# Kernel tuning notes

Measured on AMD Instinct MI355X. Metric: run time of the kernel, lower is better.

## Reference

```python
"""Hybrid decoder trunk (YOCO-style dual path): mLSTM self-decoder layers, then MoBA block-sparse cross-decoder layers.

Layers 0..N_A-1: x += mLSTM(RMSNorm(x)); x += ConvFFN(RMSNorm(x)).
After layer N_A-1 (including its ConvFFN), one shared K/V (QK-normed, partial-rotary K, per-block key means)
is computed from the residual stream and reused by every later layer.
Layers N_A..DEPTH-1: x += MoBA(own Q, shared K/V); x += ConvFFN(RMSNorm(x)).
Input x: (BATCH, SEQ, D_MODEL) float32. Output: (BATCH, SEQ, D_MODEL).
"""
import jax, jax.numpy as jnp
from jax import lax

D_MODEL = 1024
BATCH = 1
SEQ = 16384
DEPTH = 4

N_A = DEPTH // 2
N_B = DEPTH - N_A
M_HEADS = 4
M_DQK = 128
M_DV = D_MODEL // M_HEADS
M_CHUNK = 64
M_SPLITS = [M_HEADS * M_DQK, 2 * M_HEADS * M_DQK, 2 * M_HEADS * M_DQK + M_HEADS * M_DV,
            2 * M_HEADS * M_DQK + 2 * M_HEADS * M_DV, 2 * M_HEADS * M_DQK + 2 * M_HEADS * M_DV + M_HEADS]
M_IN = 2 * M_HEADS * M_DQK + 2 * M_HEADS * M_DV + 2 * M_HEADS
A_HEADS = 8
A_DH = D_MODEL // A_HEADS
ROT_DIM = A_DH // 4
ROPE_THETA = 500000.0
MOBA_BLOCK = 256
MOBA_TOPK = 3
Q_BLOCK = 128
D_FF = 2816
CONV_W = 3
EPS = 1e-6


def rmsnorm(x, g):
    xf = x.astype(jnp.float32)
    y = xf * lax.rsqrt(jnp.mean(xf * xf, axis=-1, keepdims=True) + EPS)
    return (y * g.astype(jnp.float32)).astype(x.dtype)


def rope_tables(s_len):
    pos = jnp.arange(s_len, dtype=jnp.float32)
    inv = ROPE_THETA ** (-jnp.arange(0, ROT_DIM, 2, dtype=jnp.float32) / ROT_DIM)
    ang = pos[:, None] * inv[None, :]
    return jnp.cos(ang), jnp.sin(ang)


def apply_partial_rope(t, cos, sin):
    half = ROT_DIM // 2
    t1, t2, rest = t[..., :half], t[..., half:ROT_DIM], t[..., ROT_DIM:]
    c = cos[None, :, None, :].astype(t.dtype)
    s = sin[None, :, None, :].astype(t.dtype)
    return jnp.concatenate([t1 * c - t2 * s, t2 * c + t1 * s, rest], axis=-1)


def mlstm_chunkwise(q, k, v, i_pre, f_pre):
    b_, s_, h_, dk = q.shape
    nc = s_ // M_CHUNK

    def to_chunks(t):
        t = t.astype(jnp.float32).reshape((b_, nc, M_CHUNK, h_) + t.shape[3:])
        return jnp.moveaxis(jnp.moveaxis(t, 1, 0), 3, 2)

    qc, kc, vc = to_chunks(q), to_chunks(k), to_chunks(v)
    ic = to_chunks(i_pre)
    lfc = to_chunks(jax.nn.log_sigmoid(f_pre.astype(jnp.float32)))
    tri = jnp.tril(jnp.ones((M_CHUNK, M_CHUNK), dtype=bool))

    def step(carry, inp):
        c_st, n_st, m_st = carry
        qb, kb, vb, ib, lfb = inp
        bcum = jnp.cumsum(lfb, axis=-1)
        dmat = jnp.where(tri, bcum[..., :, None] - bcum[..., None, :] + ib[..., None, :], -jnp.inf)
        inter = bcum + m_st[..., None]
        m_t = jnp.maximum(inter, jnp.max(dmat, axis=-1))
        w_inter = jnp.exp(inter - m_t)
        s = jnp.einsum('bhtd,bhsd->bhts', qb, kb) * jnp.exp(dmat - m_t[..., None])
        num = w_inter[..., None] * jnp.einsum('bhtd,bhde->bhte', qb, c_st) + jnp.einsum('bhts,bhse->bhte', s, vb)
        den = w_inter * jnp.einsum('bhtd,bhd->bht', qb, n_st) + jnp.sum(s, axis=-1)
        h = num / jnp.maximum(jnp.abs(den), jnp.exp(-m_t))[..., None]
        b_last = bcum[..., -1]
        g = b_last[..., None] - bcum + ib
        m_new = jnp.maximum(b_last + m_st, jnp.max(g, axis=-1))
        decay = jnp.exp(b_last + m_st - m_new)
        wk = jnp.exp(g - m_new[..., None])[..., None] * kb
        c_new = decay[..., None, None] * c_st + jnp.einsum('bhsd,bhse->bhde', wk, vb)
        n_new = decay[..., None] * n_st + jnp.sum(wk, axis=-2)
        return (c_new, n_new, m_new), h

    dv = v.shape[-1]
    init = (jnp.zeros((b_, h_, dk, dv), jnp.float32), jnp.zeros((b_, h_, dk), jnp.float32),
            jnp.zeros((b_, h_), jnp.float32))
    _, hs = lax.scan(step, init, (qc, kc, vc, ic, lfc))
    return jnp.transpose(hs, (1, 0, 3, 2, 4)).reshape(b_, s_, h_, dv)


def mlstm_mixer(x, norm_g, w_in, b_gates, h_norm_g, w_out):
    b_, s_, _ = x.shape
    u = rmsnorm(x, norm_g) @ w_in
    q, k, v, o, gi, gf = jnp.split(u, M_SPLITS, axis=-1)
    q = q.reshape(b_, s_, M_HEADS, M_DQK) * (M_DQK ** -0.5)
    k = k.reshape(b_, s_, M_HEADS, M_DQK)
    v = v.reshape(b_, s_, M_HEADS, M_DV)
    i_pre = gi.astype(jnp.float32) + b_gates[0]
    f_pre = gf.astype(jnp.float32) + b_gates[1]
    h = mlstm_chunkwise(q, k, v, i_pre, f_pre)
    h = rmsnorm(h, h_norm_g.reshape(M_HEADS, M_DV)).reshape(b_, s_, M_HEADS * M_DV)
    h = h * jax.nn.sigmoid(o.astype(jnp.float32))
    return h.astype(x.dtype) @ w_out


def conv_ffn(x, norm_g, w_up, conv_w, conv_b, w_down):
    s_ = x.shape[1]
    u = rmsnorm(x, norm_g) @ w_up
    up = jnp.pad(u, ((0, 0), (CONV_W - 1, 0), (0, 0)))
    c = conv_b + up[:, 0:s_] * conv_w[0]
    for j in range(1, CONV_W):
        c = c + up[:, j:j + s_] * conv_w[j]
    val, gate = jnp.split(c, 2, axis=-1)
    return (jax.nn.silu(gate) * val) @ w_down


def shared_kv(x, norm_g, w_kv, k_norm_g, cos, sin):
    b_, s_, _ = x.shape
    kv = rmsnorm(x, norm_g) @ w_kv
    k, v = jnp.split(kv, 2, axis=-1)
    k = apply_partial_rope(rmsnorm(k.reshape(b_, s_, A_HEADS, A_DH), k_norm_g), cos, sin)
    v = v.reshape(b_, s_, A_HEADS, A_DH)
    nb = -(-s_ // MOBA_BLOCK)
    pad = nb * MOBA_BLOCK - s_
    k = jnp.pad(k, ((0, 0), (0, pad), (0, 0), (0, 0)))
    v = jnp.pad(v, ((0, 0), (0, pad), (0, 0), (0, 0)))
    kb = k.reshape(b_, nb, MOBA_BLOCK, A_HEADS, A_DH).transpose(0, 3, 1, 2, 4)
    vb = v.reshape(b_, nb, MOBA_BLOCK, A_HEADS, A_DH).transpose(0, 3, 1, 2, 4)
    kmean = jnp.mean(kb.astype(jnp.float32), axis=3).astype(kb.dtype)
    return kb, vb, kmean


def moba_mixer(x, norm_g, w_q, q_norm_g, w_o, kb, vb, kmean, cos, sin):
    b_, s_, _ = x.shape
    q = (rmsnorm(x, norm_g) @ w_q).reshape(b_, s_, A_HEADS, A_DH)
    q = apply_partial_rope(rmsnorm(q, q_norm_g), cos, sin) * (A_DH ** -0.5)
    q = q.transpose(0, 2, 1, 3)
    nb = kb.shape[2]
    n_topk = min(MOBA_TOPK, nb)
    bidx = jnp.arange(b_)[:, None, None, None]
    hidx = jnp.arange(A_HEADS)[None, :, None, None]
    n_sel = n_topk * MOBA_BLOCK

    def attend_block(qi):
        start = qi * Q_BLOCK
        cur = start // MOBA_BLOCK
        qb = lax.dynamic_slice_in_dim(q, start, Q_BLOCK, axis=2)
        gate = jnp.einsum('bhqd,bhnd->bhqn', qb, kmean).astype(jnp.float32)
        gate = jnp.where(jnp.arange(nb) < cur, gate, -jnp.inf)
        _, sel = lax.top_k(gate, n_topk)
        sel_valid = jnp.arange(n_topk) < cur
        kg = kb[bidx, hidx, sel]
        vg = vb[bidx, hidx, sel]
        l_sel = jnp.einsum('bhqd,bhqjkd->bhqjk', qb, kg).astype(jnp.float32)
        l_sel = jnp.where(sel_valid[:, None], l_sel, -jnp.inf).reshape(b_, A_HEADS, Q_BLOCK, n_sel)
        ko = lax.dynamic_index_in_dim(kb, cur, axis=2, keepdims=False)
        vo = lax.dynamic_index_in_dim(vb, cur, axis=2, keepdims=False)
        l_own = jnp.einsum('bhqd,bhkd->bhqk', qb, ko).astype(jnp.float32)
        qpos = start + jnp.arange(Q_BLOCK)
        kpos = cur * MOBA_BLOCK + jnp.arange(MOBA_BLOCK)
        l_own = jnp.where(kpos[None, :] <= qpos[:, None], l_own, -jnp.inf)
        p = jax.nn.softmax(jnp.concatenate([l_sel, l_own], axis=-1), axis=-1).astype(vb.dtype)
        p_sel = p[..., :n_sel].reshape(b_, A_HEADS, Q_BLOCK, n_topk, MOBA_BLOCK)
        p_own = p[..., n_sel:]
        return jnp.einsum('bhqjk,bhqjkd->bhqd', p_sel, vg) + jnp.einsum('bhqk,bhkd->bhqd', p_own, vo)

    o = lax.map(attend_block, jnp.arange(s_ // Q_BLOCK))
    o = o.transpose(1, 0, 3, 2, 4).reshape(b_, s_, A_HEADS * A_DH)
    return o @ w_o


def setup_inputs(seed: int = 0) -> dict:
    key = jax.random.key(seed)
    ks = jax.random.split(key, 20)
    f32 = jnp.float32

    def w(k, shape, fan_in, scale=1.0):
        return jax.random.normal(k, shape, f32) * (scale * fan_in ** -0.5)

    def gain(k, shape):
        return 1.0 + 0.05 * jax.random.normal(k, shape, f32)

    res_scale = (2 * DEPTH) ** -0.5
    gate_base = jnp.stack([jnp.zeros((M_HEADS,), f32), jnp.linspace(3.0, 6.0, M_HEADS, dtype=f32)])
    return {
        'x': jax.random.normal(ks[0], (BATCH, SEQ, D_MODEL), f32),
        'a_norm': gain(ks[1], (N_A, D_MODEL)),
        'a_w_in': w(ks[2], (N_A, D_MODEL, M_IN), D_MODEL),
        'a_b_gates': gate_base[None] + 0.1 * jax.random.normal(ks[3], (N_A, 2, M_HEADS), f32),
        'a_h_norm': gain(ks[4], (N_A, M_HEADS * M_DV)),
        'a_w_out': w(ks[5], (N_A, D_MODEL, D_MODEL), D_MODEL, res_scale),
        'kv_norm': gain(ks[6], (D_MODEL,)),
        'w_kv': w(ks[7], (D_MODEL, 2 * D_MODEL), D_MODEL),
        'k_norm': gain(ks[8], (A_DH,)),
        'b_norm': gain(ks[9], (N_B, D_MODEL)),
        'b_w_q': w(ks[10], (N_B, D_MODEL, D_MODEL), D_MODEL),
        'b_q_norm': gain(ks[11], (N_B, A_DH)),
        'b_w_o': w(ks[12], (N_B, D_MODEL, D_MODEL), D_MODEL, res_scale),
        'f_norm': gain(ks[13], (DEPTH, D_MODEL)),
        'f_w_up': w(ks[14], (DEPTH, D_MODEL, 2 * D_FF), D_MODEL),
        'f_conv_w': w(ks[15], (DEPTH, CONV_W, 2 * D_FF), CONV_W),
        'f_conv_b': 0.02 * jax.random.normal(ks[16], (DEPTH, 2 * D_FF), f32),
        'f_w_down': w(ks[17], (DEPTH, D_FF, D_MODEL), D_FF, res_scale),
    }


def reference(x, a_norm, a_w_in, a_b_gates, a_h_norm, a_w_out, kv_norm, w_kv, k_norm,
              b_norm, b_w_q, b_q_norm, b_w_o, f_norm, f_w_up, f_conv_w, f_conv_b, f_w_down):
    cos, sin = rope_tables(x.shape[1])
    h = x
    kb = vb = kmean = None
    for l in range(DEPTH):
        if l < N_A:
            h = h + mlstm_mixer(h, a_norm[l], a_w_in[l], a_b_gates[l], a_h_norm[l], a_w_out[l])
        else:
            j = l - N_A
            h = h + moba_mixer(h, b_norm[j], b_w_q[j], b_q_norm[j], b_w_o[j], kb, vb, kmean, cos, sin)
        h = h + conv_ffn(h, f_norm[l], f_w_up[l], f_conv_w[l], f_conv_b[l], f_w_down[l])
        if l == N_A - 1:
            kb, vb, kmean = shared_kv(h, kv_norm, w_kv, k_norm, cos, sin)
    return h
```

## Files before the change

kernel.hip:

```cpp
#include <hip/hip_runtime.h>
#include <cstdio>
#include <cstdint>

#define MIXERS 2
#define DUP 0
#define REPS(k) ((DUP) == (k) ? 2 : 1)
#ifndef PROBE
#define PROBE 0
#endif

namespace pg8 {
#define PG8_LAS __attribute__((address_space(3)))
typedef unsigned short bf16_t;
typedef short bf16x8 __attribute__((ext_vector_type(8)));
typedef float f32x4 __attribute__((ext_vector_type(4)));
typedef unsigned u32x4 __attribute__((ext_vector_type(4)));
typedef unsigned u32x2 __attribute__((ext_vector_type(2)));
constexpr int BM = 256, BK = 64, HALF = 128, HTB = HALF * BK * 2, STAGE_BYTES = 8 * HTB, NXCD = 8, WGM = 8;

__host__ __device__ __forceinline__ int lds_byte(int r, int c) { const int st = (r >> 4) * 2 + (c >> 5), rr = r & 15, cc = c & 31, ob = rr * 64 + cc * 2; return st * 1024 + (ob ^ (((ob >> 9) & 1) << 5)); }
__host__ __device__ __forceinline__ void stage_rc(int b, int& R, int& C) { const int st = b / 1024, sb = b % 1024, swz = sb ^ (((sb >> 9) & 1) << 5); R = (st >> 1) * 16 + swz / 64; C = (st & 1) * 32 + (swz % 64) / 2; }
__host__ __device__ __forceinline__ int perm32(int rho) { const int n = rho >> 4, i = rho & 15; return 8 * (i >> 2) + 4 * n + (i & 3); }

struct Unit { int pm, pn; };
struct Gemm { const bf16_t* A; const bf16_t* Bt; int M, N, K, a_rows; };

struct StaticOrder {
    int nM, nN, nwg, G, c;
    __host__ __device__ void init(int M, int N, int G_, int c_) { nM = M / BM; nN = N / BM; nwg = nM * nN; G = G_; c = c_; }
    __host__ __device__ bool next(int i, Unit& u) const {
        const long L = (long)i * G + c; if (L >= nwg) return false;
        int wgid = (int)L; { const int q = nwg / NXCD, r = nwg % NXCD, xcd = wgid % NXCD, off = wgid / NXCD; wgid = (xcd < r ? xcd * (q + 1) : r * (q + 1) + (xcd - r) * q) + off; }
        const int nig = WGM * nN, gid = wgid / nig, fm = gid * WGM, gsz = (nM - fm) < WGM ? (nM - fm) : WGM;
        u.pm = fm + ((wgid % nig) % gsz); u.pn = (wgid % nig) / gsz; return true;
    }
    __device__ __forceinline__ void a_ready(const Unit&) const {}
    __device__ __forceinline__ void done(const Unit&) const {}
};

__device__ __forceinline__ float sh_idx(float v, int src) { return __builtin_bit_cast(float, __builtin_amdgcn_ds_bpermute(src << 2, __builtin_bit_cast(int, v))); }
__device__ __forceinline__ float sh_xor(float v, int o, int lane) { return sh_idx(v, lane ^ o); }
template <int CTRL, int ROWMASK = 0xf> __device__ __forceinline__ float dpp_add(float v) { return v + __builtin_bit_cast(float, __builtin_amdgcn_update_dpp(0, __builtin_bit_cast(int, v), CTRL, ROWMASK, 0xf, true)); }
__device__ __forceinline__ float half_sum_hi(float v) { v = dpp_add<0xB1>(v); v = dpp_add<0x4E>(v); v = dpp_add<0x141>(v); v = dpp_add<0x140>(v); return dpp_add<0x142, 0xA>(v); }
__device__ __forceinline__ float oct_sum(float v) { v = dpp_add<0xB1>(v); v = dpp_add<0x4E>(v); return dpp_add<0x141>(v); }
__device__ __forceinline__ unsigned cvt_pk_bf16(float lo, float hi) { unsigned r; asm volatile("v_cvt_pk_bf16_f32 %0, %1, %2" : "=v"(r) : "v"(lo), "v"(hi)); return r; }
__device__ __forceinline__ float rstd4(const float* ss4, int row) { const f32x4 p = *(const f32x4*)(ss4 + (size_t)row * 4); return rsqrtf(((p[0] + p[1]) + (p[2] + p[3])) * (1.0f / 1024.0f) + 1e-6f); }
#define EPI_BAR() do { asm volatile("s_waitcnt lgkmcnt(0)" ::: "memory"); __builtin_amdgcn_s_barrier(); asm volatile("" ::: "memory"); } while (0)

constexpr int TT = 16384, DD = 1024;
constexpr float NEPS = 1e-6f;

struct EpiRes {
    static constexpr bool PERM = true;
    bf16_t* hb; float* ss; float* fout;
    __device__ __forceinline__ void operator()(f32x4 (&acc)[2][2][4][2], const Unit& u, int wr, int wc, int fr_, int fq_, PG8_LAS unsigned char* el, int wid, int lane_) const {
        int ln_ = lane_; asm volatile("" : "+v"(ln_)); const int lane = ln_, fr = ln_ & 15, fq = ln_ >> 4; (void)fr_; (void)fq_;
        u32x4 pre[2][4][2];
#pragma unroll
        for (int ai = 0; ai < 2; ++ai)
#pragma unroll
            for (int m = 0; m < 4; ++m)
#pragma unroll
                for (int bj = 0; bj < 2; ++bj) pre[ai][m][bj] = *(const u32x4*)(hb + (size_t)(u.pm * BM + ai * HALF + wr * 64 + m * 16 + fr) * DD + u.pn * BM + bj * HALF + wc * 32 + 8 * fq);
#pragma unroll
        for (int ai = 0; ai < 2; ++ai)
#pragma unroll
            for (int m = 0; m < 4; ++m) {
                const int row = u.pm * BM + ai * HALF + wr * 64 + m * 16 + fr; float s = 0.f;
#pragma unroll
                for (int bj = 0; bj < 2; ++bj) {
                    const size_t off = (size_t)row * DD + u.pn * BM + bj * HALF + wc * 32 + 8 * fq;
                    const u32x4 p = pre[ai][m][bj];
                    f32x4 v0 = acc[ai][bj][m][0], v1 = acc[ai][bj][m][1];
                    v0[0] += __builtin_bit_cast(float, p[0] << 16); v0[1] += __builtin_bit_cast(float, p[0] & 0xffff0000u); v0[2] += __builtin_bit_cast(float, p[1] << 16); v0[3] += __builtin_bit_cast(float, p[1] & 0xffff0000u);
                    v1[0] += __builtin_bit_cast(float, p[2] << 16); v1[1] += __builtin_bit_cast(float, p[2] & 0xffff0000u); v1[2] += __builtin_bit_cast(float, p[3] << 16); v1[3] += __builtin_bit_cast(float, p[3] & 0xffff0000u);
                    if (fout) { *(f32x4*)(fout + off) = v0; *(f32x4*)(fout + off + 4) = v1; }
                    u32x4 w; w.x = cvt_pk_bf16(v0[0], v0[1]); w.y = cvt_pk_bf16(v0[2], v0[3]); w.z = cvt_pk_bf16(v1[0], v1[1]); w.w = cvt_pk_bf16(v1[2], v1[3]);
                    *(u32x4*)(hb + off) = w;
                    s += (v0[0] * v0[0] + v0[1] * v0[1]) + (v0[2] * v0[2] + v0[3] * v0[3]) + (v1[0] * v1[0] + v1[1] * v1[1]) + (v1[2] * v1[2] + v1[3] * v1[3]);
                }
                s += sh_xor(s, 16, lane); s += sh_xor(s, 32, lane);
                if (fq == 0) ((PG8_LAS float*)el)[(ai * HALF + wr * 64 + m * 16 + fr) * 4 + wc] = s;
            }
        EPI_BAR();
        { const int tid2 = wid * 64 + lane;
          if (ss && tid2 < 256) { const f32x4 p = *(const PG8_LAS f32x4*)((PG8_LAS float*)el + tid2 * 4); ss[(size_t)(u.pm * BM + tid2) * 4 + u.pn] = (p[0] + p[1]) + (p[2] + p[3]); } }
        EPI_BAR();
    }
};

struct EpiConv {
    static constexpr bool PERM = true;
    bf16_t* act; const float* ss; const float* cw; const float* cb;
    static __device__ __forceinline__ float ror1(float v) { return __builtin_bit_cast(float, __builtin_amdgcn_update_dpp(0, __builtin_bit_cast(int, v), 0x121, 0xf, 0xf, false)); }
    static __device__ __forceinline__ float ror2(float v) { return __builtin_bit_cast(float, __builtin_amdgcn_update_dpp(0, __builtin_bit_cast(int, v), 0x122, 0xf, 0xf, false)); }
    __device__ __forceinline__ void operator()(f32x4 (&acc)[2][2][4][2], const Unit& u, int wr, int wc, int fr_, int fq_, PG8_LAS unsigned char* el, int wid, int lane_) const {
        int ln_ = lane_; asm volatile("" : "+v"(ln_)); const int lane = ln_, fr = ln_ & 15, fq = ln_ >> 4; (void)lane; (void)fr_; (void)fq_;
        const int t0 = u.pm * 254 - 2;
        const int cl = wc * 32 + 8 * fq;
        float rs[2][4]; f32x4 cp[2][2][4];
#pragma unroll
        for (int ai = 0; ai < 2; ++ai)
#pragma unroll
            for (int m = 0; m < 4; ++m) { const int t = t0 + ai * HALF + wr * 64 + m * 16 + fr; rs[ai][m] = (t >= 0 && t < TT) ? rstd4(ss, t) : 0.f; }
#pragma unroll
        for (int n = 0; n < 2; ++n)
#pragma unroll
            for (int bj = 0; bj < 2; ++bj) { const int scol = (bj ? 2816 : 0) + u.pn * HALF + cl + 4 * n;
                cp[n][bj][0] = *(const f32x4*)(cw + scol); cp[n][bj][1] = *(const f32x4*)(cw + 5632 + scol); cp[n][bj][2] = *(const f32x4*)(cw + 2 * 5632 + scol); cp[n][bj][3] = *(const f32x4*)(cb + scol); }
#pragma unroll
        for (int ai = 0; ai < 2; ++ai)
#pragma unroll
            for (int m = 0; m < 4; ++m)
#pragma unroll
                for (int bj = 0; bj < 2; ++bj)
#pragma unroll
                    for (int n = 0; n < 2; ++n) acc[ai][bj][m][n] = acc[ai][bj][m][n] * rs[ai][m];
        PG8_LAS float* X = (PG8_LAS float*)el;
#pragma unroll
        for (int ai = 0; ai < 2; ++ai) { const int B = 2 * ai + wr;
            if (B < 3 && fr >= 14) {
#pragma unroll
                for (int bj = 0; bj < 2; ++bj)
#pragma unroll
                    for (int n = 0; n < 2; ++n) *(PG8_LAS f32x4*)(X + (B * 2 + (fr - 14)) * 256 + bj * HALF + cl + 4 * n) = acc[ai][bj][3][n];
            } }
        EPI_BAR();
// ... 795 lines not shown
        f32x16 O[2];
#pragma unroll
        for (int i = 0; i < 16; ++i) { O[0][i] = 0.f; O[1][i] = 0.f; }
#pragma unroll
        for (int kk = 0; kk < 16; ++kk) {
            const bf16x8 a0 = *(const LAS bf16x8*)(L + AP_PS + (64 * tp + r) * 528 + (16 * kk + 8 * hh) * 2), a1 = *(const LAS bf16x8*)(L + AP_PS + (64 * tp + 32 + r) * 528 + (16 * kk + 8 * hh) * 2);
            O[0] = __builtin_amdgcn_mfma_f32_32x32x16_bf16(a0, vf[kk], O[0], 0, 0, 0); O[1] = __builtin_amdgcn_mfma_f32_32x32x16_bf16(a1, vf[kk], O[1], 0, 0, 0);
        }
        const int curb = qi >> 1, nsel = curb < 3 ? curb : 3;
        if (OWN) {
            if (tid < 128) { const int t = row0 + tid; float Lo = 0.f;
#pragma unroll
                for (int w8 = 0; w8 < 8; ++w8) Lo += PSUM[w8 * 128 + tid];
                float den = Lo;
#pragma unroll
                for (int j = 0; j < 3; ++j) if (j < nsel) den += ML[((size_t)(t * 8 + h) * 3 + j) * 2 + 1];
                const float inv = 1.0f / den;
                W[tid * 4 + 0] = inv; W[tid * 4 + 1] = nsel > 0 ? inv : 0.f; W[tid * 4 + 2] = nsel > 1 ? inv : 0.f; W[tid * 4 + 3] = nsel > 2 ? inv : 0.f; }
        }
        LDS_WAIT(); __syncthreads();
        {   LAS float* OS = (LAS float*)(L + AP_PS);
#pragma unroll
            for (int q = 0; q < 2; ++q)
#pragma unroll
                for (int i = 0; i < 16; ++i) OS[(64 * tp + 32 * q + (i & 3) + 8 * (i >> 2) + 4 * hh) * 132 + 32 * dt + r] = O[q][i];
        }
        LDS_WAIT(); __syncthreads();
        {   const LAS float* OS = (const LAS float*)(L + AP_PS);
            const int rl = tid >> 2, c4 = tid & 3;
            if (!OWN) {
                const int e = (probe & 1) ? -1 : ENT[rl];
                if (e >= 0) {
                    const int te = e >> 2; bf16* dst = (te < PO_SPLIT ? PO : PO + (WS_PO2 - WS_PO) / 2 - (size_t)PO_SPLIT * 3072) + ((size_t)(te * 8 + h) * 3 + (e & 3)) * 128;
#pragma unroll
                    for (int kq = 0; kq < 4; ++kq) { const int ch = c4 + 4 * kq; const f32x4 a = *(const LAS f32x4*)(OS + rl * 132 + ch * 8), b2 = *(const LAS f32x4*)(OS + rl * 132 + ch * 8 + 4);
                        v4u w; w.x = pg8::cvt_pk_bf16(a[0], a[1]); w.y = pg8::cvt_pk_bf16(a[2], a[3]); w.z = pg8::cvt_pk_bf16(b2[0], b2[1]); w.w = pg8::cvt_pk_bf16(b2[2], b2[3]);
                        *(GAS v4u*)(dst + ch * 8) = w; }
                    if (c4 == 0) { float Ls = 0.f;
#pragma unroll
                        for (int w8 = 0; w8 < 8; ++w8) Ls += PSUM[w8 * 128 + rl];
                        float* ml = ML + ((size_t)((e >> 2) * 8 + h) * 3 + (e & 3)) * 2; ml[0] = 0.f; ml[1] = Ls; }
                }
            } else {
                const int t = row0 + rl; const f32x4 w4 = *(const LAS f32x4*)(W + rl * 4);
                const bf16* po = (t < PO_SPLIT ? PO : PO + (WS_PO2 - WS_PO) / 2 - (size_t)PO_SPLIT * 3072) + ((size_t)(t * 8 + h) * 3) * 128;
                const unsigned m0 = nsel > 0 ? 0xffffffffu : 0u, m1 = nsel > 1 ? 0xffffffffu : 0u, m2 = nsel > 2 ? 0xffffffffu : 0u;
#pragma unroll
                for (int kq = 0; kq < 4; ++kq) { const int ch = c4 + 4 * kq;
                    const f32x4 a = *(const LAS f32x4*)(OS + rl * 132 + ch * 8), b2 = *(const LAS f32x4*)(OS + rl * 132 + ch * 8 + 4);
                    v4u p0 = *(const GAS v4u*)(po + ch * 8), p1 = *(const GAS v4u*)(po + 128 + ch * 8), p2 = *(const GAS v4u*)(po + 256 + ch * 8);
                    p0 = p0 & m0; p1 = p1 & m1; p2 = p2 & m2;
                    float o8[8] = {a[0] * w4[0], a[1] * w4[0], a[2] * w4[0], a[3] * w4[0], b2[0] * w4[0], b2[1] * w4[0], b2[2] * w4[0], b2[3] * w4[0]};
#pragma unroll
                    for (int x2 = 0; x2 < 4; ++x2) {
                        o8[2 * x2] += w4[1] * __builtin_bit_cast(float, p0[x2] << 16) + w4[2] * __builtin_bit_cast(float, p1[x2] << 16) + w4[3] * __builtin_bit_cast(float, p2[x2] << 16);
                        o8[2 * x2 + 1] += w4[1] * __builtin_bit_cast(float, p0[x2] & 0xffff0000u) + w4[2] * __builtin_bit_cast(float, p1[x2] & 0xffff0000u) + w4[3] * __builtin_bit_cast(float, p2[x2] & 0xffff0000u); }
                    v4u w; w.x = pg8::cvt_pk_bf16(o8[0], o8[1]); w.y = pg8::cvt_pk_bf16(o8[2], o8[3]); w.z = pg8::cvt_pk_bf16(o8[4], o8[5]); w.w = pg8::cvt_pk_bf16(o8[6], o8[7]);
                    *(GAS v4u*)(AOUT + (size_t)(t & tmask) * 1024 + h * 128 + ch * 8) = w; }
            }
        }
        if (nxt.valid) {
#pragma unroll
            for (int j = 0; j < 4; ++j) { const int i = tid + 512 * j, rl = i >> 4, ch = i & 15; *(LAS v4u*)(Qn + rl * 272 + ch * 16) = qn[j]; }
        }
        LDS_WAIT(); __syncthreads();
        if (!nxt.valid) break;
        cur = nxt; pb ^= 1;
    }
}


struct Args { const float* in[18]; float* out; unsigned char* ws; unsigned long long ws_size; };

typedef const __attribute__((address_space(4))) Args* KArgsP;
#define KA() ({ KArgsP p_ = (KArgsP)__builtin_amdgcn_kernarg_segment_ptr(); asm volatile("" : "+s"(p_)); p_; })
#define AIN(i) ((const float*)KA()->in[i])
#define WSB ((unsigned char*)KA()->ws)
#define XIN AIN(0)
#define OUTP ((float*)KA()->out)
#define SS ((float*)(WSB + WS_SS))
#define HBP ((bf16*)(WSB + WS_HB))
#define HB ((bf16*)(WSB + WS_HB + HB_ROW0))
#define ACT ((bf16*)(WSB + WS_ACT))
enum { WK_IN = 0, WK_OUT, WK_KV, WK_Q, WK_O, WK_UP, WK_DN };
constexpr int I_IN = 16 * 96, I_SQ = 16 * 32, I_KV = 16 * 64, I_UP = 16 * 176, I_DN = 44 * 32;
#define AIN2(i) AIN(i)
#define WSB2 WSB
__device__ __forceinline__ void weight_item(int kind, int l, int r, LAS float* scr, int lane) {
    if (kind == WK_IN) { const int kb = r / 96, nb = r % 96, c0 = nb * 32;
        const float* W = AIN2(2) + (size_t)l * D * MIN_; const float* g = AIN2(1) + l * D;
        bf16* WR = (bf16*)(WSB2 + WS_WINR) + (size_t)l * 1536 * D; bf16* WTt = (bf16*)(WSB2 + WS_WINT) + (size_t)l * 1536 * D;
        if (c0 < 512) transpose_item(W, MIN_, kb * 64, c0, g, WR, D, c0, nullptr, 0, scr, lane);
        else if (c0 < 1024) transpose_item(W, MIN_, kb * 64, c0, g, WTt, D, c0 - 512, nullptr, 0, scr, lane);
        else if (c0 < 2048) transpose_item(W, MIN_, kb * 64, c0, g, WTt, D, 512 + c0 - 1024, nullptr, 0, scr, lane);
        else transpose_item(W, MIN_, kb * 64, c0, g, WR, D, 512 + c0 - 2048, nullptr, 0, scr, lane);
    } else if (kind == WK_OUT) { const int kb = r / 32, nb = r % 32;
        transpose_item(AIN2(5) + (size_t)l * D * D, D, kb * 64, nb * 32, nullptr, (bf16*)(WSB2 + WS_WOUT) + (size_t)l * D * D, D, nb * 32, nullptr, 0, scr, lane);
    } else if (kind == WK_KV) { const int kb = r / 64, nb = r % 64, c0 = nb * 32;
        if (c0 < 1024) transpose_item(AIN2(7), 2048, kb * 64, c0, AIN2(6), (bf16*)(WSB2 + WS_WK), D, c0, nullptr, 0, scr, lane);
        else transpose_item(AIN2(7), 2048, kb * 64, c0, AIN2(6), (bf16*)(WSB2 + WS_WV), D, c0 - 1024, nullptr, 0, scr, lane);
    } else if (kind == WK_Q) { const int kb = r / 32, nb = r % 32;
        transpose_item(AIN2(10) + (size_t)l * D * D, D, kb * 64, nb * 32, AIN2(9) + l * D, (bf16*)(WSB2 + WS_WQ) + (size_t)l * D * D, D, nb * 32, nullptr, 0, scr, lane);
    } else if (kind == WK_O) { const int kb = r / 32, nb = r % 32;
        transpose_item(AIN2(12) + (size_t)l * D * D, D, kb * 64, nb * 32, nullptr, (bf16*)(WSB2 + WS_WO) + (size_t)l * D * D, D, nb * 32, nullptr, 0, scr, lane);
    } else if (kind == WK_UP) { const int kb = r / 176, nb = r % 176, c0 = nb * 32;
        const int bj = c0 >= FF, cp = c0 - bj * FF, d0 = (cp / 128) * 256 + bj * 128 + (cp % 128);
        transpose_item(AIN2(14) + (size_t)l * D * FF2, FF2, kb * 64, c0, AIN2(13) + l * D, (bf16*)(WSB2 + WS_WUP) + (size_t)l * FF2 * D, D, d0, nullptr, 0, scr, lane);
    } else { const int kb = r / 32, nb = r % 32;
        transpose_item(AIN2(17) + (size_t)l * FF * D, D, kb * 64, nb * 32, nullptr, (bf16*)(WSB2 + WS_WDN) + (size_t)l * D * FF, FF, nb * 32, nullptr, 0, scr, lane); }
}
__device__ __forceinline__ void weight_set(int set, int widx, int nw, LAS float* scr, int lane) {
    if (set == 0) {
        for (int it = widx; it < I_IN; it += nw) weight_item(WK_IN, 0, it, scr, lane);
    } else if (set == 1) {
        constexpr int N = (I_SQ + I_UP + I_DN) + (I_IN + I_SQ + I_UP + I_DN);
        for (int it = widx; it < N; it += nw) { int r = it;
            if (r < I_SQ) { weight_item(WK_OUT, 0, r, scr, lane); continue; } r -= I_SQ;
            if (r < I_UP) { weight_item(WK_UP, 0, r, scr, lane); continue; } r -= I_UP;
            if (r < I_DN) { weight_item(WK_DN, 0, r, scr, lane); continue; } r -= I_DN;
            if (r < I_IN) { weight_item(WK_IN, 1, r, scr, lane); continue; } r -= I_IN;
            if (r < I_SQ) { weight_item(WK_OUT, 1, r, scr, lane); continue; } r -= I_SQ;
            if (r < I_UP) { weight_item(WK_UP, 1, r, scr, lane); continue; } r -= I_UP;
            weight_item(WK_DN, 1, r, scr, lane); }
    } else {
        constexpr int N = I_KV + 4 * I_SQ + 2 * I_UP + 2 * I_DN;
        for (int it = widx; it < N; it += nw) { int r = it;
            if (r < I_KV) { weight_item(WK_KV, 0, r, scr, lane); continue; } r -= I_KV;
            if (r < 2 * I_SQ) { weight_item(WK_Q, r / I_SQ, r % I_SQ, scr, lane); continue; } r -= 2 * I_SQ;
            if (r < 2 * I_SQ) { weight_item(WK_O, r / I_SQ, r % I_SQ, scr, lane); continue; } r -= 2 * I_SQ;
            if (r < 2 * I_UP) { weight_item(WK_UP, 2 + r / I_UP, r % I_UP, scr, lane); continue; } r -= 2 * I_UP;
            weight_item(WK_DN, 2 + r / I_DN, r % I_DN, scr, lane); }
    }
}

__global__ void __launch_bounds__(NWAVES * 64, 2) yoco_fwd(Args args) {
    extern __shared__ __attribute__((aligned(16))) unsigned char lds[];
    LAS unsigned char* L = (LAS unsigned char*)lds;
    volatile LAS unsigned* MISC = (volatile LAS unsigned*)(L + MISC_OFF);
    const int tid = threadIdx.x, lane = tid & 63, wave = __builtin_amdgcn_readfirstlane(tid >> 6);
    const int G = gridDim.x;
    for (int u = tid; u < (LDS_BYTES - RING_BYTES) / 4; u += NWAVES * 64) ((LAS unsigned*)(L + RING_BYTES))[u] = 0u;
    __syncthreads();
    (void)xcd_barrier_post((unsigned*)(WSB + WS_CTL) + CW_BAR, MISC + 8);
#define GRID_BAR() do { XcdBarrier b_; b_.bar = (unsigned*)(WSB + WS_CTL) + CW_BAR; b_.x = xb_xcc_id(); b_.st = (volatile LAS unsigned*)(L + MISC_OFF) + 8; xcd_barrier(b_); } while (0)

    for (int rp_ = 0; rp_ < REPS(1); ++rp_) {
        LAS float* scr = (LAS float*)(L + wave * 16384);
        const int gw = blockIdx.x * NWAVES + wave, NGW = G * NWAVES;
        weight_set(0, gw, NGW, scr, lane);
        { const int gt = blockIdx.x * (NWAVES * 64) + tid, NTH = G * NWAVES * 64;
          for (int i = gt; i < 2 * D * 8; i += NTH) { const int l = i / (D * 8), k = (i / 8) % D, j = i & 7;
              ((float*)(WSB + WS_WG))[i] = AIN(2)[(size_t)l * D * MIN_ + (size_t)k * MIN_ + 3072 + j] * AIN(1)[l * D + k]; } }
        { const int gt = blockIdx.x * (NWAVES * 64) + tid, NTH = G * NWAVES * 64; bf16* ON = (bf16*)(WSB + WS_ONES);
          for (int i = gt; i < 128; i += NTH) ON[128 * 1024 + i] = (bf16)0; }
        { const int gt = blockIdx.x * (NWAVES * 64) + tid, NTH = G * NWAVES * 64; float* RP = (float*)(WSB + WS_ROPE);
          for (int i = gt; i < T * 16; i += NTH) { const int pos = i >> 4, k = i & 15; const double inv = pow(500000.0, -(double)(2 * k) / 32.0), ang = (double)pos * inv;
              RP[i] = (float)cos(ang); RP[T * 16 + i] = (float)sin(ang); } }
        for (int m = gw; m < T; m += NGW) {
            const GAS f32x4* xr = (const GAS f32x4*)(XIN + (size_t)m * D) + lane; f32x4 v[4]; float s = 0.f;
#pragma unroll
            for (int j = 0; j < 4; ++j) { v[j] = xr[64 * j]; s += (v[j].x * v[j].x + v[j].y * v[j].y) + (v[j].z * v[j].z + v[j].w * v[j].w); }
            s = wave_sum(s, lane);
            GAS unsigned long long* o8 = (GAS unsigned long long*)(HB + (size_t)m * D) + lane;
#pragma unroll
            for (int j = 0; j < 4; ++j) o8[64 * j] = (unsigned long long)pk2(v[j].x, v[j].y) | ((unsigned long long)pk2(v[j].z, v[j].w) << 32);
            if (lane == 0) *(f32x4*)(SS + (size_t)m * 4) = (f32x4){s, 0.f, 0.f, 0.f};
// ... 7 lines not shown

#define GRIDN() ({ int g_ = gridDim.x; asm volatile("" : "+s"(g_)); g_; })
#define BLK() ({ int b_ = blockIdx.x; asm volatile("" : "+s"(b_)); b_; })
    LAS unsigned char* ring = L; LAS unsigned char* el = L + EPI_OFF;
#pragma unroll
    for (int l = 0; l < 4; ++l) {
#if MIXERS
        if (l < 2) {
            bf16* MQ = (bf16*)(WSB + WS_MQ); bf16* MK = (bf16*)(WSB + WS_MK); bf16* OGB = (bf16*)(WSB + WS_OG); bf16* KVT = (bf16*)(WSB + WS_KVT);
            bf16* CT = (bf16*)(WSB + WS_CT); bf16* HG = (bf16*)(WSB + WS_HG);
            float* BCUM = (float*)(WSB + WS_BCUM); float* IG = (float*)(WSB + WS_IG); float* WGT = (float*)(WSB + WS_WGT); float* DECAY = (float*)(WSB + WS_DECAY); bf16* NCT = (bf16*)(WSB + WS_NCT); bf16* WROW = (bf16*)(WSB + WS_ONES); const bf16* ZROW = (const bf16*)(WSB + WS_ONES + 256 * 1024);
            const float* ssm = SS + (size_t)((2 * l) & 3) * T * 4;
            for (int rp_ = 0; rp_ < REPS(2); ++rp_) {
            for (int c = BLK(); c < 256; c += GRIDN())
                mlstm_gates_item(L, c, HB, (const float*)(WSB + WS_WG) + (size_t)l * D * 8, ssm, AIN(3) + l * 8, BCUM, IG, WGT, DECAY, WROW);
            GRID_BAR();
            {
                pg8::Gemm g{HB, (const bf16*)(WSB + WS_WINR) + (size_t)l * 1536 * D, T, 1536, D, 256};
                pg8::StaticOrder S; S.init(T, 1536, GRIDN(), BLK());
                pg8::EpiIn E{MQ, MK, OGB, ssm};
                pg8::gemm_phase<pg8::EpiIn, pg8::StaticOrder, true, true>(ring, el, g, S, E);
            }
            {
                pg8::Gemm g{(const bf16*)(WSB + WS_WINT) + (size_t)l * 1536 * D, HB, 1536, T, D, 256};
                pg8::StaticOrder S; S.init(1536, T, GRIDN(), BLK());
                pg8::EpiInT E{KVT, ssm, 1536, 64, WGT};
                pg8::gemm_phase<pg8::EpiInT, pg8::StaticOrder, true, true>(ring, el, g, S, E);
            }
            GRID_BAR();
            }
            for (int rp_ = 0; rp_ < REPS(3); ++rp_) {
            { int t4 = threadIdx.x; asm volatile("" : "+v"(t4)); const int wv4 = __builtin_amdgcn_readfirstlane(t4 >> 6);
              if (wv4 >= 3 && rp_ == 0) weight_set(l + 1, BLK() * 5 + (wv4 - 3), GRIDN() * 5, (LAS float*)(L + (wv4 - 3) * 16384), t4 & 63); }
            mlstm_scan(KVT, DECAY, CT, NCT, WROW, ZROW, GRIDN());
            GRID_BAR();
            }
            if (DUP == 13) { mlstm_scan(KVT, DECAY, HG, HG, WROW, ZROW, GRIDN(), true); GRID_BAR(); }
            for (int rp_ = 0; rp_ < REPS(4); ++rp_) {
            mlstm_out_phase(L, GRIDN(), MQ, MK, KVT, CT, NCT, BCUM, WGT, OGB, AIN(4) + l * D, HG);
            GRID_BAR();
            }
            for (int rp_ = 0; rp_ < REPS(10); ++rp_) {
                const bool dummy = (DUP == 10) && rp_ == 0;
                pg8::Gemm g{HG, (const bf16*)(WSB + WS_WOUT) + (size_t)l * D * D, T, D, D, 256};
                pg8::StaticOrder S; S.init(T, D, GRIDN(), BLK());
                pg8::EpiRes E{HB, SS + (size_t)((2 * l + 1) & 3) * T * 4, nullptr}; (void)dummy;
                pg8::gemm_phase<pg8::EpiRes, pg8::StaticOrder, true, true>(ring, el, g, S, E);
                if (dummy) GRID_BAR();
            }
            if (0) {
                pg8::Gemm g{HG, (const bf16*)(WSB + WS_WOUT) + (size_t)l * D * D, T, D, D, 256};
                pg8::StaticOrder S; S.init(T, D, GRIDN(), BLK());
                pg8::EpiRes E{HB, SS + (size_t)((2 * l + 1) & 3) * T * 4, nullptr};
                pg8::gemm_phase<pg8::EpiRes, pg8::StaticOrder, true, true>(ring, el, g, S, E);
            }
            GRID_BAR();
        }
#if MIXERS >= 2
        else {
            const int j = l - 2;
            bf16* XK = (bf16*)(WSB + WS_XK); bf16* XVT = (bf16*)(WSB + WS_XVT); bf16* AQ = (bf16*)(WSB + WS_AQ); bf16* PO = (bf16*)(WSB + WS_PO);
            float* KMEAN = (float*)(WSB + WS_KMEAN); float* ML = (float*)(WSB + WS_ML); int* LIST = (int*)(WSB + WS_LIST); int* gcnt = (int*)(WSB + WS_GCNT) + j * 512;
            const float* ssm = SS + (size_t)((2 * l) & 3) * T * 4; const float* RP = (const float*)(WSB + WS_ROPE);
            for (int rp_ = 0; rp_ < REPS(5); ++rp_) {
            if (l == 2) {
                { pg8::Gemm g{HB, (const bf16*)(WSB + WS_WK), T, D, D, 256}; pg8::StaticOrder S; S.init(T, D, GRIDN(), BLK());
                  pg8::EpiQK E{XK, ssm, AIN(8), RP, KMEAN, 1.0f, 1};
                  pg8::gemm_phase<pg8::EpiQK, pg8::StaticOrder, true, true>(ring, el, g, S, E); }
                { pg8::Gemm g{(const bf16*)(WSB + WS_WV), HB, D, T, D, 256}; pg8::StaticOrder S; S.init(D, T, GRIDN(), BLK());
                  pg8::EpiInT E{XVT, ssm, 1024, 0, nullptr};
                  pg8::gemm_phase<pg8::EpiInT, pg8::StaticOrder, true, true>(ring, el, g, S, E); }
            }
            { pg8::Gemm g{HB, (const bf16*)(WSB + WS_WQ) + (size_t)j * D * D, T, D, D, 256}; pg8::StaticOrder S; S.init(T, D, GRIDN(), BLK());
              pg8::EpiQK E{AQ, ssm, AIN(11) + j * 128, RP, nullptr, 0.08838834764831845f * 1.4426950408889634f, 0};
              pg8::gemm_phase<pg8::EpiQK, pg8::StaticOrder, true, true>(ring, el, g, S, E); }
            GRID_BAR();
            }
            for (int rp_ = 0; rp_ < REPS(11); ++rp_) {
            const bool dummy = (DUP == 11) && rp_ == 0;
            moba_gate_phase(L, GRIDN(), AQ, KMEAN, dummy ? gcnt + 2048 : gcnt, dummy ? (int*)(WSB + WS_WINR) : LIST);
            GRID_BAR();
            }
            for (int rp_ = 0; rp_ < REPS(6); ++rp_) {
            attn_phase<false>(L, GRIDN(), gcnt, LIST, AQ, XK, XVT, PO, ML, nullptr, 0, (DUP == 6 && rp_ == 0) ? PROBE : 0);
            GRID_BAR();
            }
            for (int rp_ = 0; rp_ < REPS(12); ++rp_) {
            const bool dummy = (DUP == 12) && rp_ == 0;
            attn_phase<true>(L, GRIDN(), gcnt, LIST, AQ, XK, XVT, PO, ML, dummy ? HB : AQ, dummy ? 8191 : 0x7fffffff);
            GRID_BAR();
            }
            { int t2 = threadIdx.x; asm volatile("" : "+v"(t2)); const int gt = BLK() * (NWAVES * 64) + t2, NTH = GRIDN() * NWAVES * 64;
              unsigned zu = 0u; asm volatile("" : "+v"(zu));
              for (int i = gt; i < 128 * 1024 / 8; i += NTH) ((GAS v4u*)(HB + (size_t)T * D))[i] = (v4u){zu, zu, zu, zu}; }
            { pg8::Gemm g{AQ, (const bf16*)(WSB + WS_WO) + (size_t)j * D * D, T, D, D, 256}; pg8::StaticOrder S; S.init(T, D, GRIDN(), BLK());
              pg8::EpiRes E{HB, SS + (size_t)((2 * l + 1) & 3) * T * 4, nullptr};
              pg8::gemm_phase<pg8::EpiRes, pg8::StaticOrder, true, true>(ring, el, g, S, E); }
            GRID_BAR();
        }
#endif
#endif
        const bool mix_on = (MIXERS >= 2) || (MIXERS == 1 && l < 2);
        const int ssf = mix_on ? 2 * l + 1 : 2 * l;
#ifndef SKIP_UP
        for (int rp_ = 0; rp_ < REPS(7); ++rp_) {
            pg8::Gemm g{HBP, (const bf16*)(WSB + WS_WUP) + (size_t)l * FF2 * D, 65 * 256, FF2, D, 254};
            pg8::StaticOrder S; S.init(65 * 256, FF2, GRIDN(), BLK());
            pg8::EpiConv E{ACT, SS + (size_t)(ssf & 3) * T * 4, AIN(15) + (size_t)l * 3 * FF2, AIN(16) + (size_t)l * FF2};
            pg8::gemm_phase<pg8::EpiConv, pg8::StaticOrder, true, true>(ring, el, g, S, E);
            GRID_BAR();
        }
#endif
#ifndef SKIP_DN
        for (int rp_ = 0; rp_ < REPS(9); ++rp_) {
            const bool dummy = (DUP == 9) && rp_ == 0;
            pg8::Gemm g{ACT, (const bf16*)(WSB + WS_WDN) + (size_t)l * D * FF, T, D, FF, 256};
            pg8::StaticOrder S; S.init(T, D, GRIDN(), BLK());
            pg8::EpiRes E{HB, (l < 3) ? SS + (size_t)((2 * l + 2) & 3) * T * 4 : nullptr, (l == 3) ? OUTP : nullptr}; (void)dummy;
            pg8::gemm_phase<pg8::EpiRes, pg8::StaticOrder, true, true>(ring, el, g, S, E);
            GRID_BAR();
        }
#endif
    }
    { int t3 = threadIdx.x; asm volatile("" : "+v"(t3)); if (BLK() == 0 && t3 == 0) if (xb_ld((unsigned*)(WSB + WS_CTL) + CW_BAR + XB_TMO)) OUTP[0] = 1.0e6f; }
}

#undef WSB
#undef XIN
#undef OUTP
#undef SS
#undef HBP
#undef HB
#undef ACT
extern "C" void kernel_launch(void* const* d_in, const int* in_sizes, int n_in, void* d_out, int out_size, void* d_ws, size_t ws_size, hipStream_t stream) {
    static int grid = 0;
    if (grid == 0) {
        int dev = 0, cus = 0;
        if (n_in != 18 || out_size != T * D || ws_size < WS_END) { fprintf(stderr, "kernel_launch: unexpected problem geometry (n_in %d out %d ws %zu)\n", n_in, out_size, ws_size); grid = -1; return; }
        if (hipGetDevice(&dev) != hipSuccess || hipDeviceGetAttribute(&cus, hipDeviceAttributeMultiprocessorCount, dev) != hipSuccess) { grid = -1; return; }
        if (hipFuncSetAttribute((const void*)yoco_fwd, hipFuncAttributeMaxDynamicSharedMemorySize, LDS_BYTES) != hipSuccess) { fprintf(stderr, "hipFuncSetAttribute failed\n"); grid = -1; return; }
        (void)hipGetLastError();
        grid = cus;
    }
    if (grid < 0) return;
    (void)hipMemsetAsync((char*)d_ws + WS_CTL, 0, CTL_ZERO_BYTES, stream);
    Args a{};
    for (int i = 0; i < 18; ++i) a.in[i] = (const float*)d_in[i];
    a.out = (float*)d_out; a.ws = (unsigned char*)d_ws; a.ws_size = (unsigned long long)ws_size;
    hipLaunchKernelGGL(yoco_fwd, dim3(grid), dim3(NWAVES * 64), LDS_BYTES, stream, a);
}
```

Measured before the change: 2.516 ms.

## Replace MoBA attention phase with two-half software-pipelined variant

Adds a new attention routine that splits the workgroup into two halves with separate LDS regions. It overlaps the next item's Q gather and K fragment loads, plus the previous item's output store and combine, with the current item's QK and PV MFMA work, using triple-buffered entry slots and double-buffered partial sums. The aim is to hide global load latency and epilogue stores behind compute across consecutive work items. In exchange it uses more LDS and registers and a more intricate barrier protocol. It also drops the probe argument path.

```diff
diff --git a/kernel.hip b/kernel.hip
--- a/kernel.hip
+++ b/kernel.hip
@@ -43,6 +43,9 @@
 template <int CTRL, int ROWMASK = 0xf> __device__ __forceinline__ float dpp_add(float v) { return v + __builtin_bit_cast(float, __builtin_amdgcn_update_dpp(0, __builtin_bit_cast(int, v), CTRL, ROWMASK, 0xf, true)); }
 __device__ __forceinline__ float half_sum_hi(float v) { v = dpp_add<0xB1>(v); v = dpp_add<0x4E>(v); v = dpp_add<0x141>(v); v = dpp_add<0x140>(v); return dpp_add<0x142, 0xA>(v); }
 __device__ __forceinline__ float oct_sum(float v) { v = dpp_add<0xB1>(v); v = dpp_add<0x4E>(v); return dpp_add<0x141>(v); }
+typedef float f32x2n __attribute__((ext_vector_type(2)));
+typedef __bf16 bf16x2n __attribute__((ext_vector_type(2)));
+__device__ __forceinline__ unsigned cvt_pk_bf16n(float lo, float hi) { unsigned r; asm volatile("s_nop 0\n\tv_cvt_pk_bf16_f32 %0, %1, %2" : "=v"(r) : "v"(lo), "v"(hi)); return r; }
 __device__ __forceinline__ unsigned cvt_pk_bf16(float lo, float hi) { unsigned r; asm volatile("v_cvt_pk_bf16_f32 %0, %1, %2" : "=v"(r) : "v"(lo), "v"(hi)); return r; }
 __device__ __forceinline__ float rstd4(const float* ss4, int row) { const f32x4 p = *(const f32x4*)(ss4 + (size_t)row * 4); return rsqrtf(((p[0] + p[1]) + (p[2] + p[3])) * (1.0f / 1024.0f) + 1e-6f); }
 #define EPI_BAR() do { asm volatile("s_waitcnt lgkmcnt(0)" ::: "memory"); __builtin_amdgcn_s_barrier(); asm volatile("" ::: "memory"); } while (0)
@@ -1004,6 +1007,156 @@
 #define HBP ((bf16*)(WSB + WS_HB))
 #define HB ((bf16*)(WSB + WS_HB + HB_ROW0))
 #define ACT ((bf16*)(WSB + WS_ACT))
+constexpr int H2_BYTES = 69632, H2_QS = 0  , H2_PS = 17408  , H2_OS = 51200  ;
+constexpr int H2_PSUM = 139264  , H2_ENT = 143360  , H2_PRE = 144896  , H2_WT = 146976;
+#define H2_BAR() do { asm volatile("s_waitcnt lgkmcnt(0)" ::: "memory"); __builtin_amdgcn_s_barrier(); asm volatile("" ::: "memory"); } while (0)
+template <bool OWN>
+__device__ __forceinline__ void attn_store_rows(LAS unsigned char* L, int hf, int ht, int par, int eslot, const AItem& it, bf16* PO, float* ML, bf16* AOUT, int tmask) {
+    const int rl = ht >> 2, c4 = ht & 3, h = it.h;
+    const LAS float* PSUM = (const LAS float*)(L + H2_PSUM) + (par * 2 + hf) * 256; const LAS int* ENT = (const LAS int*)(L + H2_ENT) + eslot * 128;
+    const LAS unsigned char* OSb = L + hf * H2_BYTES + H2_OS + rl * 272;
+    const float Ls = (PSUM[rl] + PSUM[64 + rl]) + (PSUM[128 + rl] + PSUM[192 + rl]);
+    if (!OWN) {
+        const int e = ENT[64 * hf + rl];
+        if (e >= 0) {
+            const int te = e >> 2; bf16* dst = (te < PO_SPLIT ? PO : PO + (WS_PO2 - WS_PO) / 2 - (size_t)PO_SPLIT * 3072) + ((size_t)(te * 8 + h) * 3 + (e & 3)) * 128;
+#pragma unroll
+            for (int kq = 0; kq < 4; ++kq) { const int ch = c4 + 4 * kq; *(GAS v4u*)(dst + ch * 8) = *(const LAS v4u*)(OSb + ch * 16); }
+            if (c4 == 0) { float* ml = ML + ((size_t)(te * 8 + h) * 3 + (e & 3)) * 2; ml[0] = 0.f; ml[1] = Ls; }
+        }
+    } else {
+        const int t = it.row0 + 64 * hf + rl, curb = it.qi >> 1, nsel = curb < 3 ? curb : 3;
+        float den = Ls;
+#pragma unroll
+        for (int j = 0; j < 3; ++j) if (j < nsel) den += ML[((size_t)(t * 8 + h) * 3 + j) * 2 + 1];
+        const float inv = 1.0f / den;
+        const bf16* po = (t < PO_SPLIT ? PO : PO + (WS_PO2 - WS_PO) / 2 - (size_t)PO_SPLIT * 3072) + ((size_t)(t * 8 + h) * 3) * 128;
+        const unsigned m0 = nsel > 0 ? 0xffffffffu : 0u, m1 = nsel > 1 ? 0xffffffffu : 0u, m2 = nsel > 2 ? 0xffffffffu : 0u;
+#pragma unroll
+        for (int kq = 0; kq < 4; ++kq) { const int ch = c4 + 4 * kq;
+            const v4u a = *(const LAS v4u*)(OSb + ch * 16);
+            v4u p0 = *(const GAS v4u*)(po + ch * 8), p1 = *(const GAS v4u*)(po + 128 + ch * 8), p2 = *(const GAS v4u*)(po + 256 + ch * 8);
+            p0 = p0 & m0; p1 = p1 & m1; p2 = p2 & m2;
+            float o8[8];
+#pragma unroll
+            for (int x2 = 0; x2 < 4; ++x2) {
+                o8[2 * x2] = (__builtin_bit_cast(float, a[x2] << 16) + __builtin_bit_cast(float, p0[x2] << 16) + __builtin_bit_cast(float, p1[x2] << 16) + __builtin_bit_cast(float, p2[x2] << 16)) * inv;
+                o8[2 * x2 + 1] = (__builtin_bit_cast(float, a[x2] & 0xffff0000u) + __builtin_bit_cast(float, p0[x2] & 0xffff0000u) + __builtin_bit_cast(float, p1[x2] & 0xffff0000u) + __builtin_bit_cast(float, p2[x2] & 0xffff0000u)) * inv; }
+            v4u w; w.x = pg8::cvt_pk_bf16n(o8[0], o8[1]); w.y = pg8::cvt_pk_bf16n(o8[2], o8[3]); w.z = pg8::cvt_pk_bf16n(o8[4], o8[5]); w.w = pg8::cvt_pk_bf16n(o8[6], o8[7]);
+            *(GAS v4u*)(AOUT + (size_t)(t & tmask) * 1024 + h * 128 + ch * 8) = w; }
+    }
+}
+template <bool OWN>
+__device__ __forceinline__ void attn_phase2(LAS unsigned char* L, int G, const int* gcnt, const int* LIST, const bf16* AQ, const bf16* XK, const bf16* XVT, bf16* PO, float* ML, bf16* AOUT, int tmask) {
+    int tid_ = threadIdx.x; asm volatile("" : "+v"(tid_)); int tid = tid_, lane = tid & 63; const int wave = __builtin_amdgcn_readfirstlane(tid >> 6);
+    int r = lane & 31, hh = lane >> 5, ht = tid & 255; const int hw = wave & 3, hf = wave >> 2;
+    LAS int* PRE = (LAS int*)(L + H2_PRE); LAS int* WT = (LAS int*)(L + H2_WT);
+    LAS unsigned char* HB_ = L + hf * H2_BYTES;
+    int total = 0;
+    if (!OWN) {
+        int v = (gcnt[tid] + 127) >> 7;
+#pragma unroll
+        for (int o = 1; o < 64; o <<= 1) { const int u = __builtin_amdgcn_ds_bpermute((lane - o) << 2, v); if (lane >= o) v += u; }
+        if (lane == 63) WT[wave] = v;
+        LDS_WAIT(); __syncthreads();
+        int add = 0;
+#pragma unroll
+        for (int w8 = 0; w8 < 8; ++w8) if (w8 < wave) add += WT[w8];
+        PRE[tid + 1] = v + add; if (tid == 0) PRE[0] = 0;
+        LDS_WAIT(); __syncthreads();
+        total = PRE[512];
+    }
+    AItem cur = attn_get<OWN>(0, G, PRE, total, gcnt, LIST);
+    if (!cur.valid) return;
+    {   LAS int* ENT = (LAS int*)(L + H2_ENT);
+        if (!OWN) { if (tid < 128) ENT[tid] = (tid < cur.nrows) ? cur.list[cur.row0 + tid] : -1; LDS_WAIT(); __syncthreads(); }
+#pragma unroll
+        for (int j = 0; j < 4; ++j) { const int i = ht + 256 * j, rl = i >> 4, ch = i & 15; int t;
+            if (OWN) t = cur.row0 + 64 * hf + rl; else { const int e = ENT[64 * hf + rl]; t = e >= 0 ? (e >> 2) : 0; }
+            *(LAS v4u*)(HB_ + H2_QS + rl * 272 + ch * 16) = *(const GAS v4u*)(AQ + (size_t)t * 1024 + cur.h * 128 + ch * 8); }
+        LDS_WAIT(); __syncthreads();
+    }
+    bf16x8 kf[2][8], vf[16]; v4u qn[4]; int e_n = -1;
+#define H2_LD_K(IT) do { const bf16* kp_ = XK + (((size_t)((IT).b * 8 + (IT).h) * 8 + 2 * hw) * 8) * 512 + lane * 8; _Pragma("unroll") for (int kt = 0; kt < 2; ++kt) _Pragma("unroll") for (int kk = 0; kk < 8; ++kk) kf[kt][kk] = *(const bf16x8*)(kp_ + (size_t)(kt * 8 + kk) * 512); } while (0)
+#define H2_LD_V(IT) do { const bf16* vp_ = XVT + (((size_t)((IT).b * 8 + (IT).h) * 4 + hw) * 16) * 512 + lane * 8; _Pragma("unroll") for (int kk = 0; kk < 16; ++kk) vf[kk] = *(const bf16x8*)(vp_ + (size_t)kk * 512); } while (0)
+    H2_LD_K(cur);
+    if (hf == 1) H2_BAR();
+    AItem prv = cur; bool have_prev = false; int par = 0, es = 0;
+    for (int k = 0; ; ++k) {
+        { int t2_ = threadIdx.x; asm volatile("" : "+v"(t2_)); tid = t2_; lane = tid & 63; r = lane & 31; hh = lane >> 5; ht = tid & 255; }
+        const AItem nxt = attn_get<OWN>(k + 1, G, PRE, total, gcnt, LIST);
+        LAS float* PSUM = (LAS float*)(L + H2_PSUM) + (par * 2 + hf) * 256; LAS int* ENTn = (LAS int*)(L + H2_ENT) + (es == 2 ? 0 : es + 1) * 128;
+        if (!OWN && nxt.valid && hf == 0 && tid < 128) e_n = (tid < nxt.nrows) ? nxt.list[nxt.row0 + tid] : -1;
+        f32x16 S[2][2];
+#pragma unroll
+        for (int kt = 0; kt < 2; ++kt)
+#pragma unroll
+            for (int tq = 0; tq < 2; ++tq) {
+#pragma unroll
+                for (int i = 0; i < 16; ++i) S[kt][tq][i] = 0.f;
+#pragma unroll
+                for (int kk = 0; kk < 8; ++kk) { const bf16x8 bq = *(const LAS bf16x8*)(HB_ + H2_QS + (32 * tq + r) * 272 + (16 * kk + 8 * hh) * 2);
+                    S[kt][tq] = __builtin_amdgcn_mfma_f32_32x32x16_bf16(kf[kt][kk], bq, S[kt][tq], 0, 0, 0); }
+            }
+        H2_LD_V(cur);
+        H2_BAR();
+        if (!OWN && nxt.valid && hf == 0 && tid < 128) ENTn[tid] = e_n;
+#pragma unroll
+        for (int tq = 0; tq < 2; ++tq) {
+            const int t = 32 * tq + r; float ps = 0.f;
+#pragma unroll
+            for (int kt = 0; kt < 2; ++kt) {
+#pragma unroll
+                for (int i = 0; i < 16; ++i) {
+                    float sv = S[kt][tq][i];
+                    if (OWN) { const int key = 64 * hw + 32 * kt + (i & 3) + 8 * (i >> 2) + 4 * hh, lim = (cur.qi & 1) * 128 + 64 * hf + t; if (key > lim) sv = -INFINITY; }
+                    const float p = __builtin_amdgcn_exp2f(sv); S[kt][tq][i] = p; ps += p; }
+#pragma unroll
+                for (int g = 0; g < 4; ++g) { pg8::u32x2 w2; w2.x = pg8::cvt_pk_bf16n(S[kt][tq][4 * g], S[kt][tq][4 * g + 1]); w2.y = pg8::cvt_pk_bf16n(S[kt][tq][4 * g + 2], S[kt][tq][4 * g + 3]);
+                    *(LAS pg8::u32x2*)(HB_ + H2_PS + t * 528 + (64 * hw + 32 * kt + 8 * g + 4 * hh) * 2) = w2; }
+            }
+            ps += sh_xor(ps, 32, lane);
+            if (hh == 0) PSUM[hw * 64 + t] = ps;
+        }
+        if (have_prev) attn_store_rows<OWN>(L, hf, ht, par ^ 1, es == 0 ? 2 : es - 1, prv, PO, ML, AOUT, tmask);
+        H2_BAR();
+        if (nxt.valid) {
+#pragma unroll
+            for (int j = 0; j < 4; ++j) { const int i = ht + 256 * j, rl = i >> 4, ch = i & 15; int t;
+                if (OWN) t = nxt.row0 + 64 * hf + rl; else { const int e = ENTn[64 * hf + rl]; t = e >= 0 ? (e >> 2) : 0; }
+                qn[j] = *(const GAS v4u*)(AQ + (size_t)t * 1024 + nxt.h * 128 + ch * 8); }
+        }
+        f32x16 O[2];
+#pragma unroll
+        for (int i = 0; i < 16; ++i) { O[0][i] = 0.f; O[1][i] = 0.f; }
+#pragma unroll
+        for (int kk = 0; kk < 16; ++kk) {
+            const bf16x8 a0 = *(const LAS bf16x8*)(HB_ + H2_PS + r * 528 + (16 * kk + 8 * hh) * 2), a1 = *(const LAS bf16x8*)(HB_ + H2_PS + (32 + r) * 528 + (16 * kk + 8 * hh) * 2);
+            O[0] = __builtin_amdgcn_mfma_f32_32x32x16_bf16(a0, vf[kk], O[0], 0, 0, 0); O[1] = __builtin_amdgcn_mfma_f32_32x32x16_bf16(a1, vf[kk], O[1], 0, 0, 0);
+        }
+        H2_BAR();
+#pragma unroll
+        for (int tq = 0; tq < 2; ++tq)
+#pragma unroll
+            for (int i = 0; i < 16; ++i) *(LAS unsigned short*)(HB_ + H2_OS + (32 * tq + (i & 3) + 8 * (i >> 2) + 4 * hh) * 272 + (32 * hw + r) * 2) = (unsigned short)f2bf(O[tq][i]);
+        if (nxt.valid) {
+#pragma unroll
+            for (int j = 0; j < 4; ++j) { const int i = ht + 256 * j, rl = i >> 4, ch = i & 15; *(LAS v4u*)(HB_ + H2_QS + rl * 272 + ch * 16) = qn[j]; }
+            H2_LD_K(nxt);
+        }
+        H2_BAR();
+        prv = cur; have_prev = true; par ^= 1; es = (es == 2) ? 0 : es + 1;
+        if (!nxt.valid) break;
+        cur = nxt;
+    }
+    if (hf == 0) H2_BAR();
+    { int t2_ = threadIdx.x; asm volatile("" : "+v"(t2_)); ht = t2_ & 255; }
+    attn_store_rows<OWN>(L, hf, ht, par ^ 1, es == 0 ? 2 : es - 1, prv, PO, ML, AOUT, tmask);
+    LDS_WAIT(); __syncthreads();
+#undef H2_LD_K
+#undef H2_LD_V
+}
+
 enum { WK_IN = 0, WK_OUT, WK_KV, WK_Q, WK_O, WK_UP, WK_DN };
 constexpr int I_IN = 16 * 96, I_SQ = 16 * 32, I_KV = 16 * 64, I_UP = 16 * 176, I_DN = 44 * 32;
 #define AIN2(i) AIN(i)
@@ -1177,12 +1330,12 @@
             GRID_BAR();
             }
             for (int rp_ = 0; rp_ < REPS(6); ++rp_) {
-            attn_phase<false>(L, GRIDN(), gcnt, LIST, AQ, XK, XVT, PO, ML, nullptr, 0, (DUP == 6 && rp_ == 0) ? PROBE : 0);
+            attn_phase2<false>(L, GRIDN(), gcnt, LIST, AQ, XK, XVT, PO, ML, nullptr, 0);
             GRID_BAR();
             }
             for (int rp_ = 0; rp_ < REPS(12); ++rp_) {
             const bool dummy = (DUP == 12) && rp_ == 0;
-            attn_phase<true>(L, GRIDN(), gcnt, LIST, AQ, XK, XVT, PO, ML, dummy ? HB : AQ, dummy ? 8191 : 0x7fffffff);
+            attn_phase2<true>(L, GRIDN(), gcnt, LIST, AQ, XK, XVT, PO, ML, dummy ? HB : AQ, dummy ? 8191 : 0x7fffffff);
             GRID_BAR();
             }
             { int t2 = threadIdx.x; asm volatile("" : "+v"(t2)); const int gt = BLK() * (NWAVES * 64) + t2, NTH = GRIDN() * NWAVES * 64;
```

Result: faster. 2.461 ms (-2.2%).
